# Optimization experiments

Measured on AMD Instinct MI355X. Metric: run time of the kernel, lower is better.

Reference implementation:

```python
"""Hybrid autoregressive decoder trunk: DEPTH post-norm (DeepNorm) layers.

Layer i uses token mixer (i mod 2) alone:
  even layers: short gated convolution mixer  y = W_out(B * conv3(C * h)),  [B|C|h] = x W_in
  odd layers : gated DeltaNet linear attention (one combined q/k/v/z/beta/a projection,
               causal width-4 depthwise conv + SiLU on q/k/v, L2-normalised q/k,
               per-head data-dependent decay, chunked delta rule, gated RMSNorm, W_out)
Every layer is followed by a dense SwiGLU channel mixer. Each sub-layer is applied as
  x <- LayerNorm(alpha * x + f(x)),  alpha = (2*DEPTH)^(1/4).

Input : x (BATCH, SEQ, D_MODEL) float32 plus per-layer parameters (stacked per mixer type).
Output: (BATCH, SEQ, D_MODEL).
"""
import jax
import jax.numpy as jnp
from jax import lax
import numpy as np

D_MODEL = 2048
BATCH = 2
SEQ = 8192
DEPTH = 4

N_MIXERS = 2
SC_KERNEL = 3
DN_HEAD_DIM = 128
DN_KEY_HEADS = D_MODEL // DN_HEAD_DIM
DN_VALUE_HEADS = 2 * DN_KEY_HEADS
DN_KEY_DIM = DN_KEY_HEADS * DN_HEAD_DIM
DN_VALUE_DIM = DN_VALUE_HEADS * DN_HEAD_DIM
DN_QKV_DIM = 2 * DN_KEY_DIM + DN_VALUE_DIM
DN_PROJ_DIM = DN_QKV_DIM + DN_VALUE_DIM + 2 * DN_VALUE_HEADS
DN_CONV_KERNEL = 4
DN_CHUNK = 64
FFN_HIDDEN = -(-8 * D_MODEL // (3 * 256)) * 256
DEEPNORM_ALPHA = (2 * DEPTH) ** 0.25
DEEPNORM_BETA = (8 * DEPTH) ** -0.25
LN_EPS = 1e-5
RMS_EPS = 1e-6
N_SC_LAYERS = (DEPTH + 1) // 2
N_DN_LAYERS = DEPTH // 2


def layer_norm(x, gain, bias):
    xf = x.astype(jnp.float32)
    mu = jnp.mean(xf, -1, keepdims=True)
    var = jnp.mean(jnp.square(xf - mu), -1, keepdims=True)
    return ((xf - mu) * lax.rsqrt(var + LN_EPS) * gain + bias).astype(x.dtype)


def l2_normalize(t):
    return t * lax.rsqrt(jnp.sum(t * t, -1, keepdims=True) + RMS_EPS)


def causal_depthwise_conv(u, w):
    k = w.shape[0]
    s = u.shape[1]
    u_pad = jnp.pad(u, ((0, 0), (k - 1, 0), (0, 0)))
    out = u_pad[:, 0:s] * w[0]
    for j in range(1, k):
        out = out + u_pad[:, j:j + s] * w[j]
    return out


def short_conv_mixer(x, w_in, conv_w, w_out):
    proj = x @ w_in
    gate_b = proj[..., :D_MODEL]
    gate_c = proj[..., D_MODEL:2 * D_MODEL]
    h = proj[..., 2 * D_MODEL:]
    y = causal_depthwise_conv(gate_c * h, conv_w)
    return (gate_b * y) @ w_out


def chunk_gated_delta_rule(q, k, v, beta, g):
    b, s, h, dk = q.shape
    dv = v.shape[-1]
    c = DN_CHUNK
    n = s // c

    def blocks(t):
        return t.reshape(b, n, c, h, -1).transpose(0, 3, 1, 2, 4)

    q, k, v = blocks(q), blocks(k), blocks(v)
    beta = blocks(beta[..., None])[..., 0]
    g = lax.cumsum(blocks(g[..., None])[..., 0], axis=3)
    causal = jnp.tril(jnp.ones((c, c), dtype=bool))
    strict = jnp.tril(jnp.ones((c, c), dtype=bool), -1)
    decay = jnp.exp(jnp.where(causal, g[..., :, None] - g[..., None, :], -jnp.inf))
    k_beta = k * beta[..., None]
    v_beta = v * beta[..., None]
    a_kk = jnp.where(strict, jnp.einsum('bhncd,bhnmd->bhncm', k_beta, k) * decay, 0.0) + jnp.eye(c, dtype=q.dtype)
    rhs = jnp.concatenate([v_beta, k_beta * jnp.exp(g)[..., None]], axis=-1)
    sol = lax.linalg.triangular_solve(a_kk, rhs, left_side=True, lower=True)
    u = sol[..., :dv]
    w = sol[..., dv:]
    a_qk = jnp.einsum('bhncd,bhnmd->bhncm', q, k) * decay
    q_dec = q * jnp.exp(g)[..., None]
    k_tail = k * jnp.exp(g[..., -1:] - g)[..., None]
    chunk_decay = jnp.exp(g[..., -1])

    def step(state, inp):
        qd, kt, uc, wc, aqk, cd = inp
        v_new = uc - jnp.einsum('bhck,bhkv->bhcv', wc, state)
        o = jnp.einsum('bhck,bhkv->bhcv', qd, state) + jnp.einsum('bhcm,bhmv->bhcv', aqk, v_new)
        state = state * cd[..., None, None] + jnp.einsum('bhck,bhcv->bhkv', kt, v_new)
        return state, o

    xs = (jnp.moveaxis(q_dec, 2, 0), jnp.moveaxis(k_tail, 2, 0), jnp.moveaxis(u, 2, 0),
          jnp.moveaxis(w, 2, 0), jnp.moveaxis(a_qk, 2, 0), jnp.moveaxis(chunk_decay, 2, 0))
    _, o = lax.scan(step, jnp.zeros((b, h, dk, dv), q.dtype), xs)
    return o.transpose(1, 0, 3, 2, 4).reshape(b, s, h, dv)


def gated_deltanet(x, w_in, conv_w, a_log, dt_bias, norm_w, w_out):
    b, s, _ = x.shape
    proj = x @ w_in
    o1 = DN_QKV_DIM
    o2 = o1 + DN_VALUE_DIM
    o3 = o2 + DN_VALUE_HEADS
    qkv = proj[..., :o1]
    z = proj[..., o1:o2]
    beta_raw = proj[..., o2:o3]
    a_raw = proj[..., o3:]
    qkv = jax.nn.silu(causal_depthwise_conv(qkv, conv_w)).astype(jnp.float32)
    q = qkv[..., :DN_KEY_DIM].reshape(b, s, DN_KEY_HEADS, DN_HEAD_DIM)
    k = qkv[..., DN_KEY_DIM:2 * DN_KEY_DIM].reshape(b, s, DN_KEY_HEADS, DN_HEAD_DIM)
    v = qkv[..., 2 * DN_KEY_DIM:].reshape(b, s, DN_VALUE_HEADS, DN_HEAD_DIM)
    rep = DN_VALUE_HEADS // DN_KEY_HEADS
    q = jnp.repeat(l2_normalize(q) * (DN_HEAD_DIM ** -0.5), rep, axis=2)
    k = jnp.repeat(l2_normalize(k), rep, axis=2)
    beta = jax.nn.sigmoid(beta_raw.astype(jnp.float32))
    g = -jnp.exp(a_log.astype(jnp.float32)) * jax.nn.softplus(
        a_raw.astype(jnp.float32) + dt_bias.astype(jnp.float32))
    o = chunk_gated_delta_rule(q, k, v, beta, g)
    o = o * lax.rsqrt(jnp.mean(jnp.square(o), -1, keepdims=True) + RMS_EPS) * norm_w.astype(jnp.float32)
    o = o * jax.nn.silu(z.astype(jnp.float32).reshape(b, s, DN_VALUE_HEADS, DN_HEAD_DIM))
    return o.reshape(b, s, DN_VALUE_DIM).astype(x.dtype) @ w_out


def swiglu(x, w_gate_up, w_down):
    gu = x @ w_gate_up
    return (jax.nn.silu(gu[..., :FFN_HIDDEN]) * gu[..., FFN_HIDDEN:]) @ w_down


def setup_inputs(seed: int = 0) -> dict:
    key = jax.random.key(seed)
    ks = jax.random.split(key, 16)

    def normal(k, shape, scale):
        return jax.random.normal(k, shape, jnp.float32) * scale

    dt = jnp.exp(jax.random.uniform(ks[7], (N_DN_LAYERS, DN_VALUE_HEADS), jnp.float32,
                                    np.log(1e-3), np.log(1e-1)))
    return {
        'x': normal(ks[0], (BATCH, SEQ, D_MODEL), 1.0),
        'sc_w_in': normal(ks[1], (N_SC_LAYERS, D_MODEL, 3 * D_MODEL), D_MODEL ** -0.5),
        'sc_conv_w': normal(ks[2], (N_SC_LAYERS, SC_KERNEL, D_MODEL), SC_KERNEL ** -0.5),
        'sc_w_out': normal(ks[3], (N_SC_LAYERS, D_MODEL, D_MODEL), DEEPNORM_BETA * D_MODEL ** -0.5),
        'dn_w_in': normal(ks[4], (N_DN_LAYERS, D_MODEL, DN_PROJ_DIM), D_MODEL ** -0.5),
        'dn_conv_w': normal(ks[5], (N_DN_LAYERS, DN_CONV_KERNEL, DN_QKV_DIM), DN_CONV_KERNEL ** -0.5),
        'dn_a_log': jnp.log(jax.random.uniform(ks[6], (N_DN_LAYERS, DN_VALUE_HEADS), jnp.float32, 1.0, 16.0)),
        'dn_dt_bias': dt + jnp.log(-jnp.expm1(-dt)),
        'dn_norm_w': 1.0 + normal(ks[8], (N_DN_LAYERS, DN_HEAD_DIM), 0.01),
        'dn_w_out': normal(ks[9], (N_DN_LAYERS, DN_VALUE_DIM, D_MODEL), DEEPNORM_BETA * DN_VALUE_DIM ** -0.5),
        'ffn_w_gate_up': normal(ks[10], (DEPTH, D_MODEL, 2 * FFN_HIDDEN), D_MODEL ** -0.5),
        'ffn_w_down': normal(ks[11], (DEPTH, FFN_HIDDEN, D_MODEL), DEEPNORM_BETA * FFN_HIDDEN ** -0.5),
        'ln_gain': 1.0 + normal(ks[12], (DEPTH, 2, D_MODEL), 0.02),
        'ln_bias': normal(ks[13], (DEPTH, 2, D_MODEL), 0.02),
    }


def reference(x, sc_w_in, sc_conv_w, sc_w_out, dn_w_in, dn_conv_w, dn_a_log, dn_dt_bias,
              dn_norm_w, dn_w_out, ffn_w_gate_up, ffn_w_down, ln_gain, ln_bias):
    for i in range(DEPTH):
        j = i // N_MIXERS
        if i % N_MIXERS == 0:
            h = short_conv_mixer(x, sc_w_in[j], sc_conv_w[j], sc_w_out[j])
        else:
            h = gated_deltanet(x, dn_w_in[j], dn_conv_w[j], dn_a_log[j], dn_dt_bias[j],
                               dn_norm_w[j], dn_w_out[j])
        x = layer_norm(DEEPNORM_ALPHA * x + h, ln_gain[i, 0], ln_bias[i, 0])
        x = layer_norm(DEEPNORM_ALPHA * x + swiglu(x, ffn_w_gate_up[i], ffn_w_down[i]),
                       ln_gain[i, 1], ln_bias[i, 1])
    return x
```

## Files before the change

### kernel.hip

```cpp
#include <hip/hip_runtime.h>
#include <cstdio>
#include <cstdint>
namespace pg8 {
#define PG8_LAS __attribute__((address_space(3)))
typedef unsigned short bf16_t;
typedef short bf16x8 __attribute__((ext_vector_type(8)));
typedef float f32x4 __attribute__((ext_vector_type(4)));
typedef unsigned u32x4 __attribute__((ext_vector_type(4)));
constexpr int BM = 256, BK = 64, HALF = 128, HTB = HALF * BK * 2  , STAGE_BYTES = 8 * HTB, NXCD = 8, WGM = 8;

__host__ __device__ __forceinline__ int lds_byte(int r, int c) { const int st = (r >> 4) * 2 + (c >> 5), rr = r & 15, cc = c & 31, ob = rr * 64 + cc * 2; return st * 1024 + (ob ^ (((ob >> 9) & 1) << 5)); }
__host__ __device__ __forceinline__ void stage_rc(int b, int& R, int& C) { const int st = b / 1024, sb = b % 1024, swz = sb ^ (((sb >> 9) & 1) << 5); R = (st >> 1) * 16 + swz / 64; C = (st & 1) * 32 + (swz % 64) / 2; }
__host__ __device__ __forceinline__ int perm32(int rho) { const int n = rho >> 4, i = rho & 15; return 8 * (i >> 2) + 4 * n + (i & 3); }

struct Unit { int pm, pn; };
struct Gemm { const bf16_t* A; const bf16_t* Bt; int M, N, K; };

struct StaticOrder {
    int nM, nN, nwg, G, c;
    __host__ __device__ void init(int M, int N, int G_, int c_) { nM = M / BM; nN = N / BM; nwg = nM * nN; G = G_; c = c_; }
    __host__ __device__ bool next(int i, Unit& u) const {
        const long L = (long)i * G + c; if (L >= nwg) return false;
        int wgid = (int)L; { const int q = nwg / NXCD, r = nwg % NXCD, xcd = wgid % NXCD, off = wgid / NXCD; wgid = (xcd < r ? xcd * (q + 1) : r * (q + 1) + (xcd - r) * q) + off; }
        const int nig = WGM * nN, gid = wgid / nig, fm = gid * WGM, gsz = (nM - fm) < WGM ? (nM - fm) : WGM;
// ... 528 lines not shown
    for (int i = 0; i < 8; ++i) S[i] = 0.f;
    for (int c = 0; c < NCH; ++c) {
        LAS unsigned char* buf = lds + (c & 1) * BUF;
        { float f[8]; unpack8(rq, f); LAS f32x4* d = (LAS f32x4*)(buf + (lr * 128 + lp * 8) * 4); d[0] = (f32x4){f[0], f[1], f[2], f[3]}; d[1] = (f32x4){f[4], f[5], f[6], f[7]};
          unpack8(rk, f); d = (LAS f32x4*)(buf + 16384 + (lr * 128 + lp * 8) * 4); d[0] = (f32x4){f[0], f[1], f[2], f[3]}; d[1] = (f32x4){f[4], f[5], f[6], f[7]};
          if (tid < 128) { unpack8(rv, f); d = (LAS f32x4*)(buf + 32768 + (vr * 32 + vp * 8) * 4); d[0] = (f32x4){f[0], f[1], f[2], f[3]}; d[1] = (f32x4){f[4], f[5], f[6], f[7]}; }
          if (tid < 64) ((LAS float*)(buf + 36864))[tid] = rg; }
        __syncthreads();
        if (c + 1 < NCH) { const size_t adv = (size_t)(c + 1) * CT;
            rq = *(const GAS v4u*)(qsrc + adv * KDIM); rk = *(const GAS v4u*)(ksrc + adv * KDIM); if (tid < 128) rv = *(const GAS v4u*)(vsrc + adv * VDIM); if (tid < 64) rg = gsrc[adv * HV]; }
        const LAS float* qf = (const LAS float*)buf; const LAS float* kf = (const LAS float*)(buf + 16384); const LAS float* vf = (const LAS float*)(buf + 32768); const LAS float* gf = (const LAS float*)(buf + 36864);
#pragma unroll 4
        for (int tt = 0; tt < CT; ++tt) {
            const f32x4 k0 = *(const LAS f32x4*)(kf + tt * 128 + 8 * p), k1 = *(const LAS f32x4*)(kf + tt * 128 + 8 * p + 4);
            const f32x4 q0 = *(const LAS f32x4*)(qf + tt * 128 + 8 * p), q1 = *(const LAS f32x4*)(qf + tt * 128 + 8 * p + 4);
            const float vt = vf[tt * 32 + vl], bt = gf[tt], at = gf[32 + tt];
            float pred = (S[0] * k0.x + S[1] * k0.y) + (S[2] * k0.z + S[3] * k0.w) + (S[4] * k1.x + S[5] * k1.y) + (S[6] * k1.z + S[7] * k1.w);
            pred = rowsum16(pred);
            const float delta = bt * (vt - at * pred);
            S[0] = at * S[0] + k0.x * delta; S[1] = at * S[1] + k0.y * delta; S[2] = at * S[2] + k0.z * delta; S[3] = at * S[3] + k0.w * delta;
            S[4] = at * S[4] + k1.x * delta; S[5] = at * S[5] + k1.y * delta; S[6] = at * S[6] + k1.z * delta; S[7] = at * S[7] + k1.w * delta;
            float o = (S[0] * q0.x + S[1] * q0.y) + (S[2] * q0.z + S[3] * q0.w) + (S[4] * q1.x + S[5] * q1.y) + (S[6] * q1.z + S[7] * q1.w);
            o = rowsum16(o);
            if (p == 0) ob[tt * 32 + vl] = o;
        }
        __syncthreads();
        if (tid < 256) { const int orow = tid >> 3, oc = (tid & 7) * 4; const f32x4 v = *(const LAS f32x4*)(ob + orow * 32 + oc);
            *(GAS f32x4*)(O + (row0 + (size_t)c * CT + orow) * VDIM + hv * HD + vq * 32 + oc) = v; }
    }
    __syncthreads();
}


constexpr int PL_Q = 0, PL_KT = 16384, PL_K = 32768, PL_V = 49152, PL_A = 81920, PL_SM = 114688, PL_WST = 0;
__device__ __forceinline__ int rm_addr(int row, int col) { return row * 256 + (((col >> 3) ^ (row & 15)) << 4) + (col & 7) * 2; }
__device__ __forceinline__ int kt_addr(int d, int c) { return d * 128 + (((c >> 2) ^ (d & 15)) << 3) + (c & 3) * 2; }
__device__ __forceinline__ int rowof(int rho, int h) { return (rho & 3) + 8 * (rho >> 2) + 4 * h; }
__device__ __forceinline__ unsigned short bf1(float v) { return (unsigned short)(pk2(v, v) & 0xffffu); }

__device__ __forceinline__ void dn_prep_item(const bf16* QKVr, const float* cw  , const float* BA, const float* a_log, const float* dt_bias, bf16* Wf, bf16* Qf, bf16* Kf, bf16* AQKf, bf16* Uf, float* SC,
                                             LAS unsigned char* lds, int item, int tid, int wave, int lane) {
    asm volatile("" : "+v"(tid), "+v"(lane));
    const int chunk = item & 127, bk = item >> 7, hk = bk & 15, b = bk >> 4;
    const size_t tok0 = (size_t)b * SEQ + (size_t)chunk * 64;
    const size_t ki = (size_t)item;
    const int r = lane & 31, h = lane >> 5;
    LAS float* betl = (LAS float*)(lds + PL_SM);
    LAS float* gcl_ = (LAS float*)(lds + PL_SM + 512);
    LAS float* facl = (LAS float*)(lds + PL_SM + 1024);
    {   int c0, run, kind;
        if (tid < 256) { const int tq = tid & 127; kind = tid >> 7; run = tq >> 4; c0 = kind * KDIM + hk * HD + (tq & 15) * 8; }
        else { const int tv = tid - 256; kind = 2; run = tv >> 5; c0 = 2 * KDIM + hk * 2 * HD + (tv & 31) * 8; }
        const int lc = (kind == 2) ? (tid & 31) * 8 : (tid & 15) * 8;
        float w[4][8];
#pragma unroll
        for (int j = 0; j < 4; ++j)
#pragma unroll
            for (int e = 0; e < 8; e += 4) { const f32x4 a = *(const GAS f32x4*)(cw + (size_t)j * QKV + c0 + e); w[j][e] = a.x; w[j][e + 1] = a.y; w[j][e + 2] = a.z; w[j][e + 3] = a.w; }
        const size_t rr0 = tok0 + run * 8;
        const bool first = (chunk == 0) && (run == 0);
        v4u rowv[11];
#pragma unroll
        for (int q = 0; q < 11; ++q) rowv[q] = (first && q < 3) ? (v4u){0u, 0u, 0u, 0u} : *(const GAS v4u*)(QKVr + (rr0 + q - 3) * QKV + c0);
        float h3[8], h2[8], h1[8];
        unpack8(rowv[0], h3); unpack8(rowv[1], h2); unpack8(rowv[2], h1);
        const float qs = (kind == 0) ? 0.08838834764831845f : 1.0f;
#pragma unroll
        for (int q = 0; q < 8; ++q) {
            float u0[8], o[8]; float ss = 0.f;
            unpack8(rowv[3 + q], u0);
#pragma unroll
            for (int e = 0; e < 8; ++e) { const float c = w[0][e] * h3[e] + w[1][e] * h2[e] + w[2][e] * h1[e] + w[3][e] * u0[e]; o[e] = silu_f(c); ss += o[e] * o[e]; h3[e] = h2[e]; h2[e] = h1[e]; h1[e] = u0[e]; }
            ss = sum16(ss);
            const float sc = (kind == 2) ? 1.0f : qs / sqrtf(ss + RMS_EPS);
#pragma unroll
            for (int e = 0; e < 8; ++e) o[e] *= sc;
            const v4u pv = pack8(o); const int row = run * 8 + q;
            if (kind == 0) *(LAS v4u*)(lds + PL_Q + rm_addr(row, lc)) = pv;
            else if (kind == 1) { *(LAS v4u*)(lds + PL_K + rm_addr(row, lc)) = pv;
                const unsigned kw[4] = {pv.x, pv.y, pv.z, pv.w};
#pragma unroll
                for (int e2 = 0; e2 < 8; ++e2) *(LAS unsigned short*)(lds + PL_KT + kt_addr(lc + e2, row)) = (unsigned short)((kw[e2 >> 1] >> ((e2 & 1) * 16)) & 0xffffu); }
            else *(LAS v4u*)(lds + PL_V + (lc >> 7) * 16384 + row * 256 + (lc & 127) * 2) = pv;
        }
    }
    if (wave < 2) { const int hv = 2 * hk + wave; const size_t tk = tok0 + lane;
        const float br = BA[tk * 64 + hv], ar = BA[tk * 64 + HV + hv];
        const float xx = ar + dt_bias[hv];
        const float sp = fmaxf(xx, 0.f) + log1pf(__expf(-fabsf(xx)));
        const float bt = 1.f / (1.f + __expf(-br)); float gc = -__expf(a_log[hv]) * sp;
#pragma unroll
        for (int o = 1; o < 64; o <<= 1) { const float t = __shfl_up(gc, o); if (lane >= o) gc += t; }
        const float gl = __shfl(gc, 63);
        betl[wave * 64 + lane] = bt; gcl_[wave * 64 + lane] = gc; const float eg = __expf(gc);
        facl[(wave * 2 + 0) * 64 + lane] = bt; facl[(wave * 2 + 1) * 64 + lane] = bt * eg;
        float* sc = SC + ((size_t)(b * HV + hv) * 128 + chunk) * 256;
        sc[lane] = eg; sc[64 + lane] = __expf(gl - gc); if (lane == 0) sc[128] = __expf(gl); }
    LDS_WAIT(); __syncthreads();
    {   f32x16 acc = {};
        if (wave < 4) { const int tc = wave >> 1, tm = wave & 1;
#pragma unroll
            for (int ks = 0; ks < 8; ++ks) { const bf16x8 a = *(const LAS bf16x8*)(lds + PL_K + rm_addr(32 * tc + r, 16 * ks + 8 * h)), bb = *(const LAS bf16x8*)(lds + PL_K + rm_addr(32 * tm + r, 16 * ks + 8 * h));
                acc = __builtin_amdgcn_mfma_f32_32x32x16_bf16(a, bb, acc, 0, 0, 0); }
#pragma unroll
            for (int hvl = 0; hvl < 2; ++hvl) { const int m = 32 * tm + r; const float gm = gcl_[hvl * 64 + m];
#pragma unroll
                for (int rho = 0; rho < 16; ++rho) { const int c = 32 * tc + rowof(rho, h); const float e = __expf(fminf(gcl_[hvl * 64 + c] - gm, 0.f));
                    const float val = (c > m) ? betl[hvl * 64 + c] * acc[rho] * e : 0.f;
                    *(LAS float*)(lds + PL_A + hvl * 16384 + (c * 64 + m) * 4) = val; } }
        } else { const int tm = (wave - 4) >> 1, tcp = (wave - 4) & 1;
#pragma unroll
            for (int ks = 0; ks < 8; ++ks) { const bf16x8 a = *(const LAS bf16x8*)(lds + PL_K + rm_addr(32 * tm + r, 16 * ks + 8 * h)), bb = *(const LAS bf16x8*)(lds + PL_Q + rm_addr(32 * tcp + r, 16 * ks + 8 * h));
                acc = __builtin_amdgcn_mfma_f32_32x32x16_bf16(a, bb, acc, 0, 0, 0); }
#pragma unroll
            for (int hvl = 0; hvl < 2; ++hvl) { const int cp = 32 * tcp + r; const float gp = gcl_[hvl * 64 + cp]; float val[16];
#pragma unroll
                for (int rho = 0; rho < 16; ++rho) { const int m = 32 * tm + rowof(rho, h); const float e = __expf(fminf(gp - gcl_[hvl * 64 + m], 0.f)); val[rho] = (cp >= m) ? acc[rho] * e : 0.f; }
                bf16* dst = AQKf + ((size_t)(b * HV + 2 * hk + hvl) * 128 + chunk) * 4096 + ((tcp * 2 + tm) * 2) * 512 + lane * 8;
                v4u w0, w1; w0.x = pk2(val[0], val[1]); w0.y = pk2(val[2], val[3]); w0.z = pk2(val[4], val[5]); w0.w = pk2(val[6], val[7]);
                w1.x = pk2(val[8], val[9]); w1.y = pk2(val[10], val[11]); w1.z = pk2(val[12], val[13]); w1.w = pk2(val[14], val[15]);
                *(GAS v4u*)dst = w0; *(GAS v4u*)(dst + 512) = w1; } }
#pragma unroll
        for (int e = 0; e < 2; ++e) { const int f = 2 * wave + e;
            { const int t = f >> 3, i = (f >> 1) & 3, s = f & 1, row = 32 * t + r, col0 = 32 * i + 16 * s + 4 * h;
              const v2u lo = *(const LAS v2u*)(lds + PL_Q + rm_addr(row, col0)), hi = *(const LAS v2u*)(lds + PL_Q + rm_addr(row, col0 + 8));
              *(GAS v4u*)(Qf + ki * 8192 + f * 512 + lane * 8) = (v4u){lo.x, lo.y, hi.x, hi.y}; }
            { const int i = f >> 2, t = (f >> 1) & 1, s = f & 1, d = 32 * i + r, c0 = 32 * t + 16 * s + 4 * h;
              const v2u lo = *(const LAS v2u*)(lds + PL_KT + kt_addr(d, c0)), hi = *(const LAS v2u*)(lds + PL_KT + kt_addr(d, c0 + 8));
              *(GAS v4u*)(Kf + ki * 8192 + f * 512 + lane * 8) = (v4u){lo.x, lo.y, hi.x, hi.y}; } }
    }
    LDS_WAIT(); __syncthreads();
    {   const int hvl = wave >> 2, q4 = wave & 3; const bool isw = q4 >= 2; const int col = 64 * (q4 & 1) + lane;
        const LAS float* Am = (const LAS float*)(lds + PL_A + hvl * 16384);
        const LAS float* fc = facl + (hvl * 2 + (isw ? 1 : 0)) * 64;
        float X[64]; f32x4 ar[2][16];
        ar[1][0] = *(const LAS f32x4*)(Am + 64);
#pragma unroll
        for (int i = 0; i < 64; ++i) {
            const int sa = isw ? (PL_K + rm_addr(i, col)) : (PL_V + hvl * 16384 + i * 256 + col * 2);
            const float rv = __uint_as_float((unsigned)(*(const LAS unsigned short*)(lds + sa)) << 16), fv = fc[i];
            if (i + 1 < 64) {
#pragma unroll
                for (int c = 0; c < (i + 1 + 3) / 4; ++c) ar[(i + 1) & 1][c] = *(const LAS f32x4*)(Am + (i + 1) * 64 + 4 * c); }
            __builtin_amdgcn_sched_barrier(0);
            float acc = fv * rv, acc1 = 0.f, acc2 = 0.f, acc3 = 0.f;
#pragma unroll
            for (int j0 = 0; j0 < i; j0 += 4) { const f32x4 a = ar[i & 1][j0 >> 2];
                acc -= a.x * X[j0]; if (j0 + 1 < i) acc1 -= a.y * X[j0 + 1]; if (j0 + 2 < i) acc2 -= a.z * X[j0 + 2]; if (j0 + 3 < i) acc3 -= a.w * X[j0 + 3]; }
            X[i] = (acc + acc1) + (acc2 + acc3);
            __builtin_amdgcn_sched_barrier(0); }
        const size_t ci = (size_t)(b * HV + 2 * hk + hvl) * 128 + chunk;
        if (!isw) { const int jd = col >> 5, dl = col & 31;
#pragma unroll
            for (int t = 0; t < 2; ++t)
#pragma unroll
                for (int hh = 0; hh < 2; ++hh) { v4u w0, w1;
                    w0.x = pk2(X[32 * t + rowof(0, hh)], X[32 * t + rowof(1, hh)]); w0.y = pk2(X[32 * t + rowof(2, hh)], X[32 * t + rowof(3, hh)]); w0.z = pk2(X[32 * t + rowof(4, hh)], X[32 * t + rowof(5, hh)]); w0.w = pk2(X[32 * t + rowof(6, hh)], X[32 * t + rowof(7, hh)]);
                    w1.x = pk2(X[32 * t + rowof(8, hh)], X[32 * t + rowof(9, hh)]); w1.y = pk2(X[32 * t + rowof(10, hh)], X[32 * t + rowof(11, hh)]); w1.z = pk2(X[32 * t + rowof(12, hh)], X[32 * t + rowof(13, hh)]); w1.w = pk2(X[32 * t + rowof(14, hh)], X[32 * t + rowof(15, hh)]);
                    bf16* dst = Uf + ci * 8192 + (size_t)(((jd * 2 + t) * 64 + hh * 32 + dl) * 16);
                    *(GAS v4u*)dst = w0; *(GAS v4u*)(dst + 8) = w1; }
        } else {
#pragma unroll
            for (int i = 0; i < 64; ++i) *(LAS unsigned short*)(lds + PL_WST + hvl * 16384 + rm_addr(i, col)) = bf1(-X[i]);
        }
    }
    LDS_WAIT(); __syncthreads();
#pragma unroll
    for (int e = 0; e < 4; ++e) { const int idx = wave * 4 + e, hvl = idx >> 4, f = idx & 15, t = f >> 3, i = (f >> 1) & 3, s = f & 1, row = 32 * t + r, col0 = 32 * i + 16 * s + 4 * h;
        const v2u lo = *(const LAS v2u*)(lds + PL_WST + hvl * 16384 + rm_addr(row, col0)), hi = *(const LAS v2u*)(lds + PL_WST + hvl * 16384 + rm_addr(row, col0 + 8));
        *(GAS v4u*)(Wf + ((size_t)(b * HV + 2 * hk + hvl) * 128 + chunk) * 8192 + f * 512 + lane * 8) = (v4u){lo.x, lo.y, hi.x, hi.y}; }
    LDS_WAIT(); __syncthreads();
}

__device__ __forceinline__ void dn_scan_phase(const bf16* Wf, const bf16* Qf, const bf16* Kf, const bf16* AQKf, const bf16* Uf, const float* SC, float* O, LAS unsigned char* lds, int unit, int wave, int lane) {
    constexpr int BUFB = 58368, NST = SEQ / 64;
    const int bh = unit >> 2, jd = unit & 3, b = bh >> 5, hv = bh & 31, hk = hv >> 1;
    const size_t ci0 = (size_t)(b * HV + hv) * 128, ki0 = (size_t)(b * HK + hk) * 128;
    const int r = lane & 31, h = lane >> 5;
    if (wave > 0) {
        const bf16* src; size_t stride;
        if (wave <= 2) { src = Wf + ci0 * 8192 + (wave - 1) * 4096; stride = 8192; }
        else if (wave <= 4) { src = Qf + ki0 * 8192 + (wave - 3) * 4096; stride = 8192; }
        else if (wave <= 6) { src = Kf + ki0 * 8192 + (wave - 5) * 4096; stride = 8192; }
        else { src = AQKf + ci0 * 4096; stride = 4096; }
        src += lane * 8;
        const float* ssrc = SC + ci0 * 256 + lane * 4;
        const int dofs = (wave - 1) * 8192 + lane * 16;
        v4u RA[8], RB[8]; f32x4 RsA = {0.f, 0.f, 0.f, 0.f}, RsB = {0.f, 0.f, 0.f, 0.f};
#define LD_SET(R, Rs, st) do { const bf16* sp_ = src + (size_t)(st) * stride; _Pragma("unroll") for (int e = 0; e < 8; ++e) R[e] = *(const GAS v4u*)(sp_ + e * 512); if (wave == 1) Rs = *(const GAS f32x4*)(ssrc + (size_t)(st) * 256); } while (0)
#define ST_SET(R, Rs, st) do { LAS unsigned char* bp_ = lds + ((st) & 1) * BUFB; _Pragma("unroll") for (int e = 0; e < 8; ++e) *(LAS v4u*)(bp_ + dofs + e * 1024) = R[e]; if (wave == 1) *(LAS f32x4*)(bp_ + 57344 + lane * 16) = Rs; } while (0)
        LD_SET(RA, RsA, 0); ST_SET(RA, RsA, 0);
        LD_SET(RA, RsA, 1); LD_SET(RB, RsB, 2);
        for (int n = 0; n < NST; n += 2) {
            LDS_WAIT(); __builtin_amdgcn_s_barrier(); asm volatile("" ::: "memory");
            if (n + 1 < NST) ST_SET(RA, RsA, n + 1);
            if (n + 3 < NST) LD_SET(RA, RsA, n + 3);
            LDS_WAIT(); __builtin_amdgcn_s_barrier(); asm volatile("" ::: "memory");
            if (n + 2 < NST) ST_SET(RB, RsB, n + 2);
            if (n + 4 < NST) LD_SET(RB, RsB, n + 4);
        }
#undef LD_SET
#undef ST_SET
    } else {
// ... 110 lines not shown
#undef FRAG
#undef PK8
    }
    LDS_WAIT(); __syncthreads();
}

__device__ __forceinline__ void dn_gnorm_phase(const float* O, const bf16* Z, const float* nw, bf16* A3, int gw, int NGW, int lane) {
    constexpr int NCG = VDIM / 512, NITEMS = M * NCG;
    float wv[8];
    { const f32x4 a = *(const GAS f32x4*)(nw + (lane & 15) * 8), b = *(const GAS f32x4*)(nw + (lane & 15) * 8 + 4); wv[0] = a.x; wv[1] = a.y; wv[2] = a.z; wv[3] = a.w; wv[4] = b.x; wv[5] = b.y; wv[6] = b.z; wv[7] = b.w; }
#pragma unroll 4
    for (int it = gw; it < NITEMS; it += NGW) {
        const int cgp = it % NCG, row = it / NCG, c0 = cgp * 512 + lane * 8;
        const f32x4 a = *(const GAS f32x4*)(O + (size_t)row * VDIM + c0), b = *(const GAS f32x4*)(O + (size_t)row * VDIM + c0 + 4);
        float z[8]; unpack8(*(const GAS v4u*)(Z + (size_t)row * VDIM + c0), z);
        float o[8] = {a.x, a.y, a.z, a.w, b.x, b.y, b.z, b.w};
        float ss = 0.f;
#pragma unroll
        for (int e = 0; e < 8; ++e) ss += o[e] * o[e];
        ss = sum16(ss);
        const float rs = 1.f / sqrtf(ss * (1.f / HD) + RMS_EPS);
#pragma unroll
        for (int e = 0; e < 8; ++e) o[e] = o[e] * rs * wv[e] * silu_f(z[e]);
        *(GAS v4u*)(A3 + (size_t)row * VDIM + c0) = pack8(o);
    }
}

struct Args { const float* in[14]; float* out; unsigned char* ws; int ph_lo, ph_hi, li, pad; };
__device__ __forceinline__ unsigned long long ptab_get(LAS unsigned char* lds, int i) {
    volatile LAS unsigned* p = (volatile LAS unsigned*)(lds + PTAB_OFF) + 2 * i;
    const unsigned lo = __builtin_amdgcn_readfirstlane(p[0]), hi = __builtin_amdgcn_readfirstlane(p[1]);
    return ((unsigned long long)hi << 32) | lo;
}
#ifndef REP_MASK
#define REP_MASK 0
#endif
#define REPS(t) for (int rep_ = 0; rep_ < 1 + ((REP_MASK >> (t)) & 1); ++rep_)
#define PIN(i) ((const float*)ptab_get(lds, (i)))
#define POUT ((float*)ptab_get(lds, 14))
#define PWS ((unsigned char*)ptab_get(lds, 15))
#define LOCAL_IDS int tid = threadIdx.x; asm volatile("" : "+v"(tid)); const int lane = tid & 63, wave = __builtin_amdgcn_readfirstlane(tid >> 6); const int G = gridDim.x, bx = blockIdx.x; \
    const int vcu = (G % 8 == 0) ? (bx % 8) * (G / 8) + bx / 8 : bx; const int gw = vcu * NWAVES + wave, NGW = G * NWAVES, gt = vcu * (NWAVES * 64) + tid, NGT = G * NWAVES * 64; \
    unsigned char* const ws = PWS; (void)lane; (void)gw; (void)NGW; (void)gt; (void)NGT; (void)ws
__global__ void __launch_bounds__(NWAVES * 64, 2) fwd(Args args) {
    extern __shared__ __attribute__((aligned(16))) unsigned char lds_raw[];
    LAS unsigned char* lds = (LAS unsigned char*)lds_raw;
    volatile LAS unsigned* MISC = (volatile LAS unsigned*)(lds + MISC_OFF);
    for (int u = threadIdx.x; u < (LDS_BYTES - LDSCTL_OFF) / 4; u += NWAVES * 64) ((LAS unsigned*)(lds + LDSCTL_OFF))[u] = 0u;
    __syncthreads();
    if (threadIdx.x == 0) {
        LAS unsigned long long* pt = (LAS unsigned long long*)(lds + PTAB_OFF);
#pragma unroll
        for (int i = 0; i < 14; ++i) pt[i] = (unsigned long long)args.in[i];
        pt[14] = (unsigned long long)args.out; pt[15] = (unsigned long long)args.ws;
    }
    __syncthreads();
    if (threadIdx.x == 0) { LAS unsigned* pw = (LAS unsigned*)(lds + PTAB_OFF) + 32; pw[0] = (unsigned)args.ph_lo; pw[1] = (unsigned)args.ph_hi; }
    if (!MK_PER_PHASE) (void)xcd_barrier_post((unsigned*)(args.ws + WS_CTL) + CW_BAR, MISC + 8);
    __syncthreads();
#define PH_LO ((int)__builtin_amdgcn_readfirstlane(((volatile LAS unsigned*)(lds + PTAB_OFF))[32]))
#define PH_HI ((int)__builtin_amdgcn_readfirstlane(((volatile LAS unsigned*)(lds + PTAB_OFF))[33]))
#define IN(k) (PH_LO <= (k) && (k) < PH_HI)
#define SEAM(k) do { if (!MK_PER_PHASE) { if (IN(k) && IN((k) + 1)) { XcdBarrier bar_; bar_.bar = (unsigned*)(PWS + WS_CTL) + CW_BAR; bar_.x = xb_xcc_id(); bar_.st = MISC + 8; xcd_barrier(bar_); } } } while (0)

    if (IN(0)) REPS(0) { LOCAL_IDS; Ptrs P; P.x = PIN(0); P.sc_w_in = PIN(1); P.sc_w_out = PIN(3); P.dn_w_in = PIN(4); P.dn_w_out = PIN(9); P.ffn_gu = PIN(10); P.ffn_down = PIN(11); P.ws = ws;
        p0_prologue(P, lds, gw, NGW, wave, lane); }
// ... 6 lines not shown
        if ((L & 1) == 0) {
            if (IN(pb + 0)) REPS(1) {
                LOCAL_IDS;
                pg8::Gemm g{(const bf16*)(ws + WS_XB), (const bf16*)(ws + WS_W_SCIN) + (size_t)j * 3 * DM * DM, M, 3 * DM, DM}; pg8::StaticOrder S; S.init(M, 3 * DM, G, bx);
                pg8::EpiGate<0> E{(bf16*)(ws + WS_GB), DM, (bf16*)(ws + WS_CU), DM, DM / 256};
                pg8::gemm_phase<pg8::EpiGate<0>, pg8::StaticOrder, PG8_ALIGN, PG8_SP2>(lds + RING_OFF, g, S, E);
            }
            SEAM(pb + 0);
            if (IN(pb + 1)) REPS(2) { LOCAL_IDS; sc_conv_phase((const bf16*)(ws + WS_GB), (const bf16*)(ws + WS_CU), PIN(2) + (size_t)j * 3 * DM, (bf16*)(ws + WS_A2), gt, NGT); }
            SEAM(pb + 1);
            if (IN(pb + 2)) REPS(3) {
                LOCAL_IDS;
                pg8::Gemm g{(const bf16*)(ws + WS_A2), (const bf16*)(ws + WS_W_SCOUT) + (size_t)j * DM * DM, M, DM, DM}; pg8::StaticOrder S; S.init(M, DM, G, bx);
                pg8::EpiStore2 E{(bf16*)(ws + WS_H1), DM, (bf16*)(ws + WS_H1), DM, 1 << 30};
                pg8::gemm_phase<pg8::EpiStore2, pg8::StaticOrder, PG8_ALIGN, PG8_SP2>(lds + RING_OFF, g, S, E);
            }
            SEAM(pb + 2);
            if (IN(pb + 3)) { LOCAL_IDS; ln_phase((L == 0) ? PIN(0) : (const float*)POUT, (const bf16*)(ws + WS_H1), PIN(12) + (size_t)(L * 2) * DM, PIN(13) + (size_t)(L * 2) * DM, POUT, (bf16*)(ws + WS_XB), gw, NGW, lane); }
            SEAM(pb + 3);
            fb = pb + 4;
        } else {
            if (IN(pb + 0)) REPS(5) {
                LOCAL_IDS;
                pg8::Gemm g{(const bf16*)(ws + WS_XB), (const bf16*)(ws + WS_W_DNIN) + (size_t)j * DNP_MAIN * DM, M, DNP_MAIN, DM}; pg8::StaticOrder S; S.init(M, DNP_MAIN, G, bx);
                pg8::EpiStore2 E{(bf16*)(ws + WS_QKV), QKV, (bf16*)(ws + WS_Z), VDIM, QKV};
                pg8::gemm_phase<pg8::EpiStore2, pg8::StaticOrder, PG8_ALIGN, PG8_SP2>(lds + RING_OFF, g, S, E);
            }
            if (IN(pb + 0)) {
                LOCAL_IDS;
                for (int u = bx; u < M / 64; u += G) ba_phase((const bf16*)(ws + WS_XB), (const bf16*)(ws + WS_W_BA) + (size_t)j * 64 * DM, (float*)(ws + WS_BA), lds, u, wave, lane);
            }
            SEAM(pb + 0);
#if DN_CHUNKED
            if (IN(pb + 2)) REPS(7) { LOCAL_IDS; for (int it = vcu; it < BATCH * HK * (SEQ / 64); it += G)
                dn_prep_item((const bf16*)(ws + WS_QKV), PIN(5) + (size_t)j * 4 * QKV, (const float*)(ws + WS_BA), PIN(6) + j * HV, PIN(7) + j * HV,
                             (bf16*)(ws + WS_WF2), (bf16*)(ws + WS_QF), (bf16*)(ws + WS_KF), (bf16*)(ws + WS_AQKF), (bf16*)(ws + WS_UF2), (float*)(ws + WS_SC), lds, it, tid, wave, lane); }
            SEAM(pb + 2);
            if (IN(pb + 3)) REPS(12) { LOCAL_IDS; for (int u = vcu; u < BATCH * HV * 4; u += G)
                dn_scan_phase((const bf16*)(ws + WS_WF2), (const bf16*)(ws + WS_QF), (const bf16*)(ws + WS_KF), (const bf16*)(ws + WS_AQKF), (const bf16*)(ws + WS_UF2), (const float*)(ws + WS_SC), (float*)(ws + WS_O), lds, u, wave, lane); }
            SEAM(pb + 3);
            if (IN(pb + 4)) REPS(8) { LOCAL_IDS; dn_gnorm_phase((const float*)(ws + WS_O), (const bf16*)(ws + WS_Z), PIN(8) + j * HD, (bf16*)(ws + WS_A3), gw, NGW, lane); }
#else
            if (IN(pb + 1)) REPS(6) { LOCAL_IDS; dn_pre_phase((const bf16*)(ws + WS_QKV), PIN(5) + (size_t)j * 4 * QKV, (bf16*)(ws + WS_QC), (bf16*)(ws + WS_KC), (bf16*)(ws + WS_VC), (const float*)(ws + WS_BA), PIN(6) + j * HV, PIN(7) + j * HV,
                                                       (float*)(ws + WS_BETA), (float*)(ws + WS_DEC), (float*)(ws + WS_GL), gw, NGW, lane, gt, NGT); }
            SEAM(pb + 1);
            if (IN(pb + 2)) REPS(7) { LOCAL_IDS; for (int u = vcu; u < BATCH * HV * 4; u += G) dn_naive_phase((const bf16*)(ws + WS_QC), (const bf16*)(ws + WS_KC), (const bf16*)(ws + WS_VC), (const float*)(ws + WS_BETA), (const float*)(ws + WS_DEC), (float*)(ws + WS_O), lds, u, tid); }
            SEAM(pb + 2);
            SEAM(pb + 3);
            if (IN(pb + 4)) REPS(8) { LOCAL_IDS; dn_gnorm_phase((const float*)(ws + WS_O), (const bf16*)(ws + WS_Z), PIN(8) + j * HD, (bf16*)(ws + WS_A3), gw, NGW, lane); }
#endif
            SEAM(pb + 4);
            if (IN(pb + 5)) REPS(9) {
                LOCAL_IDS;
                pg8::Gemm g{(const bf16*)(ws + WS_A3), (const bf16*)(ws + WS_W_DNOUT) + (size_t)j * DM * VDIM, M, DM, VDIM}; pg8::StaticOrder S; S.init(M, DM, G, bx);
                pg8::EpiStore2 E{(bf16*)(ws + WS_H1), DM, (bf16*)(ws + WS_H1), DM, 1 << 30};
                pg8::gemm_phase<pg8::EpiStore2, pg8::StaticOrder, PG8_ALIGN, PG8_SP2>(lds + RING_OFF, g, S, E);
            }
            SEAM(pb + 5);
            if (IN(pb + 6)) { LOCAL_IDS; ln_phase((const float*)POUT, (const bf16*)(ws + WS_H1), PIN(12) + (size_t)(L * 2) * DM, PIN(13) + (size_t)(L * 2) * DM, POUT, (bf16*)(ws + WS_XB), gw, NGW, lane); }
            SEAM(pb + 6);
            fb = pb + 7;
        }
        if (IN(fb + 0)) REPS(10) {
            LOCAL_IDS;
            pg8::Gemm g{(const bf16*)(ws + WS_XB), (const bf16*)(ws + WS_W_GU) + (size_t)L * 2 * FF * DM, M, 2 * FF, DM}; pg8::StaticOrder S; S.init(M, 2 * FF, G, bx);
            pg8::EpiGate<1> E{(bf16*)(ws + WS_HID), FF, (bf16*)(ws + WS_HID), FF, 0};
            pg8::gemm_phase<pg8::EpiGate<1>, pg8::StaticOrder, PG8_ALIGN, PG8_SP2>(lds + RING_OFF, g, S, E);
        }
        SEAM(fb + 0);
// ... 39 lines not shown
```

Before: 8.875 ms.

## Restructure DeltaNet chunk prep: blocked triangular solve with MFMA and prefetched rows

```diff
diff --git a/kernel.hip b/kernel.hip
--- a/kernel.hip
+++ b/kernel.hip
@@ -584,14 +584,24 @@
 }
 
 
-constexpr int PL_Q = 0, PL_KT = 16384, PL_K = 32768, PL_V = 49152, PL_A = 81920, PL_SM = 114688, PL_WST = 0;
+constexpr int PL_Q = 0, PL_K = 16384, PL_KT = 32768, PL_VT = 49152, PL_A = 81920, PL_SM = 114688, PL_T0 = 116736, PL_TB = 0;
 __device__ __forceinline__ int rm_addr(int row, int col) { return row * 256 + (((col >> 3) ^ (row & 15)) << 4) + (col & 7) * 2; }
-__device__ __forceinline__ int kt_addr(int d, int c) { return d * 128 + (((c >> 2) ^ (d & 15)) << 3) + (c & 3) * 2; }
+__device__ __forceinline__ int kt_addr(int d, int c) { return d * 128 + ((((c >> 3) ^ (d >> 3)) & 7) << 4) + (c & 7) * 2; }
 __device__ __forceinline__ int rowof(int rho, int h) { return (rho & 3) + 8 * (rho >> 2) + 4 * h; }
 __device__ __forceinline__ unsigned short bf1(float v) { return (unsigned short)(pk2(v, v) & 0xffffu); }
 
-__device__ __forceinline__ void dn_prep_item(const bf16* QKVr, const float* cw  , const float* BA, const float* a_log, const float* dt_bias, bf16* Wf, bf16* Qf, bf16* Kf, bf16* AQKf, bf16* Uf, float* SC,
-                                             LAS unsigned char* lds, int item, int tid, int wave, int lane) {
+__device__ __forceinline__ void prep_load_rows(const bf16* QKVr, int item, int tid, v4u (&rowv)[11]) {
+    const int chunk = item & 127, bk = item >> 7, hk = bk & 15, b = bk >> 4;
+    int c0, run;
+    if (tid < 256) { const int tq = tid & 127; run = tq >> 4; c0 = (tid >> 7) * KDIM + hk * HD + (tq & 15) * 8; }
+    else { const int tv = tid - 256; run = tv >> 5; c0 = 2 * KDIM + hk * 2 * HD + (tv & 31) * 8; }
+    const size_t rr0 = (size_t)b * SEQ + (size_t)chunk * 64 + run * 8;
+    const bool first = (chunk == 0) && (run == 0);
+#pragma unroll
+    for (int q = 0; q < 11; ++q) rowv[q] = (first && q < 3) ? (v4u){0u, 0u, 0u, 0u} : *(const GAS v4u*)(QKVr + (rr0 + q - 3) * QKV + c0);
+}
+template <int STG> __device__ __forceinline__ void dn_prep_item(const bf16* QKVr, const float* cw  , const float* BA, const float* a_log, const float* dt_bias, bf16* Wf, bf16* Qf, bf16* Kf, bf16* AQKf, bf16* Uf, float* SC,
+                                             LAS unsigned char* lds, int item, int next_item, v4u (&rowv)[11], int tid, int wave, int lane) {
     asm volatile("" : "+v"(tid), "+v"(lane));
     const int chunk = item & 127, bk = item >> 7, hk = bk & 15, b = bk >> 4;
     const size_t tok0 = (size_t)b * SEQ + (size_t)chunk * 64;
@@ -600,6 +610,7 @@
     LAS float* betl = (LAS float*)(lds + PL_SM);
     LAS float* gcl_ = (LAS float*)(lds + PL_SM + 512);
     LAS float* facl = (LAS float*)(lds + PL_SM + 1024);
+    if (STG & 1) {
     {   int c0, run, kind;
         if (tid < 256) { const int tq = tid & 127; kind = tid >> 7; run = tq >> 4; c0 = kind * KDIM + hk * HD + (tq & 15) * 8; }
         else { const int tv = tid - 256; kind = 2; run = tv >> 5; c0 = 2 * KDIM + hk * 2 * HD + (tv & 31) * 8; }
@@ -609,31 +620,34 @@
         for (int j = 0; j < 4; ++j)
 #pragma unroll
             for (int e = 0; e < 8; e += 4) { const f32x4 a = *(const GAS f32x4*)(cw + (size_t)j * QKV + c0 + e); w[j][e] = a.x; w[j][e + 1] = a.y; w[j][e + 2] = a.z; w[j][e + 3] = a.w; }
-        const size_t rr0 = tok0 + run * 8;
-        const bool first = (chunk == 0) && (run == 0);
-        v4u rowv[11];
-#pragma unroll
-        for (int q = 0; q < 11; ++q) rowv[q] = (first && q < 3) ? (v4u){0u, 0u, 0u, 0u} : *(const GAS v4u*)(QKVr + (rr0 + q - 3) * QKV + c0);
         float h3[8], h2[8], h1[8];
         unpack8(rowv[0], h3); unpack8(rowv[1], h2); unpack8(rowv[2], h1);
         const float qs = (kind == 0) ? 0.08838834764831845f : 1.0f;
+        unsigned pw[8][4];
 #pragma unroll
         for (int q = 0; q < 8; ++q) {
             float u0[8], o[8]; float ss = 0.f;
             unpack8(rowv[3 + q], u0);
 #pragma unroll
             for (int e = 0; e < 8; ++e) { const float c = w[0][e] * h3[e] + w[1][e] * h2[e] + w[2][e] * h1[e] + w[3][e] * u0[e]; o[e] = silu_f(c); ss += o[e] * o[e]; h3[e] = h2[e]; h2[e] = h1[e]; h1[e] = u0[e]; }
-            ss = sum16(ss);
+            ss = rowsum16(ss);
             const float sc = (kind == 2) ? 1.0f : qs / sqrtf(ss + RMS_EPS);
 #pragma unroll
             for (int e = 0; e < 8; ++e) o[e] *= sc;
             const v4u pv = pack8(o); const int row = run * 8 + q;
+            pw[q][0] = pv.x; pw[q][1] = pv.y; pw[q][2] = pv.z; pw[q][3] = pv.w;
             if (kind == 0) *(LAS v4u*)(lds + PL_Q + rm_addr(row, lc)) = pv;
-            else if (kind == 1) { *(LAS v4u*)(lds + PL_K + rm_addr(row, lc)) = pv;
-                const unsigned kw[4] = {pv.x, pv.y, pv.z, pv.w};
-#pragma unroll
-                for (int e2 = 0; e2 < 8; ++e2) *(LAS unsigned short*)(lds + PL_KT + kt_addr(lc + e2, row)) = (unsigned short)((kw[e2 >> 1] >> ((e2 & 1) * 16)) & 0xffffu); }
-            else *(LAS v4u*)(lds + PL_V + (lc >> 7) * 16384 + row * 256 + (lc & 127) * 2) = pv;
+            else if (kind == 1) *(LAS v4u*)(lds + PL_K + rm_addr(row, lc)) = pv;
+        }
+        if (next_item >= 0) prep_load_rows(QKVr, next_item, tid, rowv);
+        if (kind != 0) {
+            const int tbase = (kind == 1) ? PL_KT : PL_VT;
+#pragma unroll
+            for (int e2 = 0; e2 < 8; ++e2) { v4u t; unsigned tw[4];
+#pragma unroll
+                for (int pr = 0; pr < 4; ++pr) { const unsigned a = pw[2 * pr][e2 >> 1], bq = pw[2 * pr + 1][e2 >> 1]; tw[pr] = (e2 & 1) ? ((a >> 16) | (bq & 0xffff0000u)) : ((a & 0xffffu) | (bq << 16)); }
+                t.x = tw[0]; t.y = tw[1]; t.z = tw[2]; t.w = tw[3];
+                *(LAS v4u*)(lds + tbase + kt_addr(lc + e2, run * 8)) = t; }
         }
     }
     if (wave < 2) { const int hv = 2 * hk + wave; const size_t tk = tok0 + lane;
@@ -648,7 +662,9 @@
         facl[(wave * 2 + 0) * 64 + lane] = bt; facl[(wave * 2 + 1) * 64 + lane] = bt * eg;
         float* sc = SC + ((size_t)(b * HV + hv) * 128 + chunk) * 256;
         sc[lane] = eg; sc[64 + lane] = __expf(gl - gc); if (lane == 0) sc[128] = __expf(gl); }
+    }
     LDS_WAIT(); __syncthreads();
+    if (STG & 2)
     {   f32x16 acc = {};
         if (wave < 4) { const int tc = wave >> 1, tm = wave & 1;
 #pragma unroll
@@ -656,9 +672,12 @@
                 acc = __builtin_amdgcn_mfma_f32_32x32x16_bf16(a, bb, acc, 0, 0, 0); }
 #pragma unroll
             for (int hvl = 0; hvl < 2; ++hvl) { const int m = 32 * tm + r; const float gm = gcl_[hvl * 64 + m];
-#pragma unroll
-                for (int rho = 0; rho < 16; ++rho) { const int c = 32 * tc + rowof(rho, h); const float e = __expf(fminf(gcl_[hvl * 64 + c] - gm, 0.f));
-                    const float val = (c > m) ? betl[hvl * 64 + c] * acc[rho] * e : 0.f;
+                f32x4 g4[4], b4[4];
+#pragma unroll
+                for (int g = 0; g < 4; ++g) { g4[g] = *(const LAS f32x4*)(gcl_ + hvl * 64 + 32 * tc + 8 * g + 4 * h); b4[g] = *(const LAS f32x4*)(betl + hvl * 64 + 32 * tc + 8 * g + 4 * h); }
+#pragma unroll
+                for (int rho = 0; rho < 16; ++rho) { const int c = 32 * tc + rowof(rho, h); const float e = __expf(fminf(g4[rho >> 2][rho & 3] - gm, 0.f));
+                    const float val = (c > m) ? b4[rho >> 2][rho & 3] * acc[rho] * e : 0.f;
                     *(LAS float*)(lds + PL_A + hvl * 16384 + (c * 64 + m) * 4) = val; } }
         } else { const int tm = (wave - 4) >> 1, tcp = (wave - 4) & 1;
 #pragma unroll
@@ -666,8 +685,11 @@
                 acc = __builtin_amdgcn_mfma_f32_32x32x16_bf16(a, bb, acc, 0, 0, 0); }
 #pragma unroll
             for (int hvl = 0; hvl < 2; ++hvl) { const int cp = 32 * tcp + r; const float gp = gcl_[hvl * 64 + cp]; float val[16];
-#pragma unroll
-                for (int rho = 0; rho < 16; ++rho) { const int m = 32 * tm + rowof(rho, h); const float e = __expf(fminf(gp - gcl_[hvl * 64 + m], 0.f)); val[rho] = (cp >= m) ? acc[rho] * e : 0.f; }
+                f32x4 g4[4];
+#pragma unroll
+                for (int g = 0; g < 4; ++g) g4[g] = *(const LAS f32x4*)(gcl_ + hvl * 64 + 32 * tm + 8 * g + 4 * h);
+#pragma unroll
+                for (int rho = 0; rho < 16; ++rho) { const int m = 32 * tm + rowof(rho, h); const float e = __expf(fminf(gp - g4[rho >> 2][rho & 3], 0.f)); val[rho] = (cp >= m) ? acc[rho] * e : 0.f; }
                 bf16* dst = AQKf + ((size_t)(b * HV + 2 * hk + hvl) * 128 + chunk) * 4096 + ((tcp * 2 + tm) * 2) * 512 + lane * 8;
                 v4u w0, w1; w0.x = pk2(val[0], val[1]); w0.y = pk2(val[2], val[3]); w0.z = pk2(val[4], val[5]); w0.w = pk2(val[6], val[7]);
                 w1.x = pk2(val[8], val[9]); w1.y = pk2(val[10], val[11]); w1.z = pk2(val[12], val[13]); w1.w = pk2(val[14], val[15]);
@@ -682,45 +704,81 @@
               *(GAS v4u*)(Kf + ki * 8192 + f * 512 + lane * 8) = (v4u){lo.x, lo.y, hi.x, hi.y}; } }
     }
     LDS_WAIT(); __syncthreads();
-    {   const int hvl = wave >> 2, q4 = wave & 3; const bool isw = q4 >= 2; const int col = 64 * (q4 & 1) + lane;
-        const LAS float* Am = (const LAS float*)(lds + PL_A + hvl * 16384);
-        const LAS float* fc = facl + (hvl * 2 + (isw ? 1 : 0)) * 64;
-        float X[64]; f32x4 ar[2][16];
-        ar[1][0] = *(const LAS f32x4*)(Am + 64);
-#pragma unroll
-        for (int i = 0; i < 64; ++i) {
-            const int sa = isw ? (PL_K + rm_addr(i, col)) : (PL_V + hvl * 16384 + i * 256 + col * 2);
-            const float rv = __uint_as_float((unsigned)(*(const LAS unsigned short*)(lds + sa)) << 16), fv = fc[i];
-            if (i + 1 < 64) {
-#pragma unroll
-                for (int c = 0; c < (i + 1 + 3) / 4; ++c) ar[(i + 1) & 1][c] = *(const LAS f32x4*)(Am + (i + 1) * 64 + 4 * c); }
+    if ((STG & 4) && wave < 2) {
+        const int hvl = wave, blk = h, m = r;
+        const LAS float* Ah = (const LAS float*)(lds + PL_A + hvl * 16384);
+        const LAS float* Ab = Ah + (32 * blk) * 64 + 32 * blk;
+        float X[32]; f32x4 ar[2][8];
+        ar[1][0] = *(const LAS f32x4*)(Ab + 64);
+#pragma unroll
+        for (int i = 0; i < 32; ++i) {
+            if (i + 1 < 32) {
+#pragma unroll
+                for (int c = 0; c < (i + 1 + 3) / 4; ++c) ar[(i + 1) & 1][c] = *(const LAS f32x4*)(Ab + (i + 1) * 64 + 4 * c); }
             __builtin_amdgcn_sched_barrier(0);
-            float acc = fv * rv, acc1 = 0.f, acc2 = 0.f, acc3 = 0.f;
+            float acc = (i == m) ? 1.f : 0.f, acc1 = 0.f, acc2 = 0.f, acc3 = 0.f;
 #pragma unroll
             for (int j0 = 0; j0 < i; j0 += 4) { const f32x4 a = ar[i & 1][j0 >> 2];
                 acc -= a.x * X[j0]; if (j0 + 1 < i) acc1 -= a.y * X[j0 + 1]; if (j0 + 2 < i) acc2 -= a.z * X[j0 + 2]; if (j0 + 3 < i) acc3 -= a.w * X[j0 + 3]; }
             X[i] = (acc + acc1) + (acc2 + acc3);
             __builtin_amdgcn_sched_barrier(0); }
+        LAS unsigned char* t0 = lds + PL_T0 + hvl * 4096;
+        if (blk == 0) {
+#pragma unroll
+            for (int q = 0; q < 4; ++q) { v4u w; w.x = pk2(X[8 * q + 0], X[8 * q + 1]); w.y = pk2(X[8 * q + 2], X[8 * q + 3]); w.z = pk2(X[8 * q + 4], X[8 * q + 5]); w.w = pk2(X[8 * q + 6], X[8 * q + 7]);
+                *(LAS v4u*)(t0 + m * 64 + q * 16) = w; }
+        } else {
+#pragma unroll
+            for (int i = 0; i < 32; ++i) *(LAS unsigned short*)(t0 + 2048 + i * 64 + m * 2) = bf1(X[i]);
+        }
+        LDS_WAIT();
+        f32x16 Yv = {}, T10 = {};
+#pragma unroll
+        for (int sidx = 0; sidx < 2; ++sidx) { const LAS float* ap = Ah + (32 + r) * 64 + 16 * sidx + 8 * h; const f32x4 a0 = *(const LAS f32x4*)ap, a1 = *(const LAS f32x4*)(ap + 4);
+            const bf16x8 af = __builtin_bit_cast(bf16x8, (v4u){pk2(a0.x, a0.y), pk2(a0.z, a0.w), pk2(a1.x, a1.y), pk2(a1.z, a1.w)});
+            const bf16x8 bq = *(const LAS bf16x8*)(t0 + r * 64 + (16 * sidx + 8 * h) * 2);
+            Yv = __builtin_amdgcn_mfma_f32_32x32x16_bf16(af, bq, Yv, 0, 0, 0); }
+#pragma unroll
+        for (int sidx = 0; sidx < 2; ++sidx) { const v2u lo = *(const LAS v2u*)(t0 + 2048 + r * 64 + (16 * sidx + 4 * h) * 2), hi = *(const LAS v2u*)(t0 + 2048 + r * 64 + (16 * sidx + 8 + 4 * h) * 2);
+            const bf16x8 af = __builtin_bit_cast(bf16x8, (v4u){lo.x, lo.y, hi.x, hi.y});
+            const bf16x8 bq = __builtin_bit_cast(bf16x8, (v4u){pk2(Yv[8 * sidx + 0], Yv[8 * sidx + 1]), pk2(Yv[8 * sidx + 2], Yv[8 * sidx + 3]), pk2(Yv[8 * sidx + 4], Yv[8 * sidx + 5]), pk2(Yv[8 * sidx + 6], Yv[8 * sidx + 7])});
+            T10 = __builtin_amdgcn_mfma_f32_32x32x16_bf16(af, bq, T10, 0, 0, 0); }
+        LAS unsigned char* tb = lds + PL_TB + (hvl * 2) * 8192; LAS unsigned char* tbg = tb + 8192;
+        { const float bm = betl[hvl * 64 + lane], bgm = facl[(hvl * 2 + 1) * 64 + lane];
+#pragma unroll
+          for (int i = 0; i < 32; ++i) { const int a = kt_addr(32 * blk + i, lane); *(LAS unsigned short*)(tb + a) = bf1(X[i] * bm); *(LAS unsigned short*)(tbg + a) = bf1(X[i] * bgm); }
+          if (blk == 1) {
+#pragma unroll
+              for (int i = 0; i < 32; ++i) { const int a = kt_addr(i, lane); *(LAS unsigned short*)(tb + a) = 0; *(LAS unsigned short*)(tbg + a) = 0; } } }
+        { const float bm = betl[hvl * 64 + m], bgm = facl[(hvl * 2 + 1) * 64 + m];
+#pragma unroll
+          for (int rho = 0; rho < 16; ++rho) { const int a = kt_addr(32 + rowof(rho, h), m); *(LAS unsigned short*)(tb + a) = bf1(-T10[rho] * bm); *(LAS unsigned short*)(tbg + a) = bf1(-T10[rho] * bgm); } }
+    }
+    LDS_WAIT(); __syncthreads();
+    if (STG & 8)
+#pragma unroll
+    for (int e = 0; e < 4; ++e) { const int idx = wave * 4 + e, hvl = idx >> 4, job = idx & 15;
+        const LAS unsigned char* tb = lds + PL_TB + (hvl * 2) * 8192; const LAS unsigned char* tbg = tb + 8192;
         const size_t ci = (size_t)(b * HV + 2 * hk + hvl) * 128 + chunk;
-        if (!isw) { const int jd = col >> 5, dl = col & 31;
-#pragma unroll
-            for (int t = 0; t < 2; ++t)
-#pragma unroll
-                for (int hh = 0; hh < 2; ++hh) { v4u w0, w1;
-                    w0.x = pk2(X[32 * t + rowof(0, hh)], X[32 * t + rowof(1, hh)]); w0.y = pk2(X[32 * t + rowof(2, hh)], X[32 * t + rowof(3, hh)]); w0.z = pk2(X[32 * t + rowof(4, hh)], X[32 * t + rowof(5, hh)]); w0.w = pk2(X[32 * t + rowof(6, hh)], X[32 * t + rowof(7, hh)]);
-                    w1.x = pk2(X[32 * t + rowof(8, hh)], X[32 * t + rowof(9, hh)]); w1.y = pk2(X[32 * t + rowof(10, hh)], X[32 * t + rowof(11, hh)]); w1.z = pk2(X[32 * t + rowof(12, hh)], X[32 * t + rowof(13, hh)]); w1.w = pk2(X[32 * t + rowof(14, hh)], X[32 * t + rowof(15, hh)]);
-                    bf16* dst = Uf + ci * 8192 + (size_t)(((jd * 2 + t) * 64 + hh * 32 + dl) * 16);
-                    *(GAS v4u*)dst = w0; *(GAS v4u*)(dst + 8) = w1; }
-        } else {
-#pragma unroll
-            for (int i = 0; i < 64; ++i) *(LAS unsigned short*)(lds + PL_WST + hvl * 16384 + rm_addr(i, col)) = bf1(-X[i]);
-        }
-    }
-    LDS_WAIT(); __syncthreads();
-#pragma unroll
-    for (int e = 0; e < 4; ++e) { const int idx = wave * 4 + e, hvl = idx >> 4, f = idx & 15, t = f >> 3, i = (f >> 1) & 3, s = f & 1, row = 32 * t + r, col0 = 32 * i + 16 * s + 4 * h;
-        const v2u lo = *(const LAS v2u*)(lds + PL_WST + hvl * 16384 + rm_addr(row, col0)), hi = *(const LAS v2u*)(lds + PL_WST + hvl * 16384 + rm_addr(row, col0 + 8));
-        *(GAS v4u*)(Wf + ((size_t)(b * HV + 2 * hk + hvl) * 128 + chunk) * 8192 + f * 512 + lane * 8) = (v4u){lo.x, lo.y, hi.x, hi.y}; }
+        f32x16 acc = {};
+        if (job < 8) { const int tc = job >> 2, jd = job & 3;
+#pragma unroll
+            for (int ks = 0; ks < 4; ++ks) { const bf16x8 a = *(const LAS bf16x8*)(tb + kt_addr(32 * tc + r, 16 * ks + 8 * h)), bq = *(const LAS bf16x8*)(lds + PL_VT + kt_addr(hvl * 128 + 32 * jd + r, 16 * ks + 8 * h));
+                acc = __builtin_amdgcn_mfma_f32_32x32x16_bf16(a, bq, acc, 0, 0, 0); }
+            v4u w0, w1; w0.x = pk2(acc[0], acc[1]); w0.y = pk2(acc[2], acc[3]); w0.z = pk2(acc[4], acc[5]); w0.w = pk2(acc[6], acc[7]);
+            w1.x = pk2(acc[8], acc[9]); w1.y = pk2(acc[10], acc[11]); w1.z = pk2(acc[12], acc[13]); w1.w = pk2(acc[14], acc[15]);
+            bf16* dst = Uf + ci * 8192 + (size_t)(((jd * 2 + tc) * 64 + lane) * 16);
+            *(GAS v4u*)dst = w0; *(GAS v4u*)(dst + 8) = w1;
+        } else { const int i = (job - 8) >> 1, t = (job - 8) & 1;
+#pragma unroll
+            for (int ks = 0; ks < 4; ++ks) { const bf16x8 a = *(const LAS bf16x8*)(lds + PL_KT + kt_addr(32 * i + r, 16 * ks + 8 * h)), bq = *(const LAS bf16x8*)(tbg + kt_addr(32 * t + r, 16 * ks + 8 * h));
+                acc = __builtin_amdgcn_mfma_f32_32x32x16_bf16(a, bq, acc, 0, 0, 0); }
+            v4u w0, w1; w0.x = pk2(-acc[0], -acc[1]); w0.y = pk2(-acc[2], -acc[3]); w0.z = pk2(-acc[4], -acc[5]); w0.w = pk2(-acc[6], -acc[7]);
+            w1.x = pk2(-acc[8], -acc[9]); w1.y = pk2(-acc[10], -acc[11]); w1.z = pk2(-acc[12], -acc[13]); w1.w = pk2(-acc[14], -acc[15]);
+            bf16* dst = Wf + ci * 8192 + ((t * 4 + i) * 2) * 512 + lane * 8;
+            *(GAS v4u*)dst = w0; *(GAS v4u*)(dst + 512) = w1;
+        }
+    }
     LDS_WAIT(); __syncthreads();
 }
 
@@ -897,6 +955,9 @@
     const unsigned lo = __builtin_amdgcn_readfirstlane(p[0]), hi = __builtin_amdgcn_readfirstlane(p[1]);
     return ((unsigned long long)hi << 32) | lo;
 }
+#ifndef PREP_PROBE
+#define PREP_PROBE 0
+#endif
 #ifndef REP_MASK
 #define REP_MASK 0
 #endif
@@ -969,9 +1030,12 @@
             }
             SEAM(pb + 0);
 #if DN_CHUNKED
-            if (IN(pb + 2)) REPS(7) { LOCAL_IDS; for (int it = vcu; it < BATCH * HK * (SEQ / 64); it += G)
-                dn_prep_item((const bf16*)(ws + WS_QKV), PIN(5) + (size_t)j * 4 * QKV, (const float*)(ws + WS_BA), PIN(6) + j * HV, PIN(7) + j * HV,
-                             (bf16*)(ws + WS_WF2), (bf16*)(ws + WS_QF), (bf16*)(ws + WS_KF), (bf16*)(ws + WS_AQKF), (bf16*)(ws + WS_UF2), (float*)(ws + WS_SC), lds, it, tid, wave, lane); }
+            if (IN(pb + 2)) { LOCAL_IDS; constexpr int NIT = BATCH * HK * (SEQ / 64);
+                v4u rowv[11];
+                prep_load_rows((const bf16*)(ws + WS_QKV), vcu < NIT ? vcu : 0, tid, rowv);
+                for (int it = vcu; it < NIT; it += G)
+                    dn_prep_item<15>((const bf16*)(ws + WS_QKV), PIN(5) + (size_t)j * 4 * QKV, (const float*)(ws + WS_BA), PIN(6) + j * HV, PIN(7) + j * HV,
+                                     (bf16*)(ws + WS_WF2), (bf16*)(ws + WS_QF), (bf16*)(ws + WS_KF), (bf16*)(ws + WS_AQKF), (bf16*)(ws + WS_UF2), (float*)(ws + WS_SC), lds, it, (it + G < NIT) ? it + G : -1, rowv, tid, wave, lane); }
             SEAM(pb + 2);
             if (IN(pb + 3)) REPS(12) { LOCAL_IDS; for (int u = vcu; u < BATCH * HV * 4; u += G)
                 dn_scan_phase((const bf16*)(ws + WS_WF2), (const bf16*)(ws + WS_QF), (const bf16*)(ws + WS_KF), (const bf16*)(ws + WS_AQKF), (const bf16*)(ws + WS_UF2), (const float*)(ws + WS_SC), (float*)(ws + WS_O), lds, u, wave, lane); }
```

New measurement: 8.695 ms. 1.02x faster.
